# Optimization experiments

Measured on AMD Instinct MI355X. Metric: run time of the kernel, lower is better.

The kernel has to match this reference:

```python
import jax, jax.numpy as jnp
from jax import lax

D_MODEL = 2048
BATCH = 1
SEQ = 16384
DEPTH = 4

N_MIXERS = 2
NSA_HEADS = 16
NSA_GROUPS = 4
NSA_HEAD_DIM = 128
NSA_REP = NSA_HEADS // NSA_GROUPS
CMP_LEN = 32
CMP_STRIDE = 16
SEL_BLOCK = 64
N_SELECT = 16
WINDOW = 512
Q_BLOCK = 128
NSA_IN = NSA_HEADS * NSA_HEAD_DIM + 6 * NSA_GROUPS * NSA_HEAD_DIM + 3 * NSA_HEADS
ML_HEADS = 8
ML_V_DIM = D_MODEL // ML_HEADS
ML_QK_DIM = ML_V_DIM // 2
ML_CHUNK = 64
ML_IN = 2 * ML_HEADS * ML_QK_DIM + 2 * ML_HEADS * ML_V_DIM + 2 * ML_HEADS
D_FF = -(-8 * D_MODEL // (3 * 256)) * 256
EPS = 1e-6
NEG_INIT = -1e30


def rms_norm(x, g):
    x32 = x.astype(jnp.float32)
    y = x32 * lax.rsqrt(jnp.mean(x32 * x32, axis=-1, keepdims=True) + EPS)
    return (y * g.astype(jnp.float32)).astype(x.dtype)


def masked_softmax(s, mask):
    s = jnp.where(mask, s.astype(jnp.float32), -jnp.inf)
    m = jnp.max(s, axis=-1, keepdims=True)
    m = jnp.where(jnp.isfinite(m), m, 0.0)
    p = jnp.exp(s - m)
    return p / jnp.maximum(jnp.sum(p, axis=-1, keepdims=True), 1e-30)


def compress_kv(kv, pos, w1, b1, w2):
    B, S, G, dh = kv.shape
    n_cmp = (S - CMP_LEN) // CMP_STRIDE + 1
    idx = jnp.arange(n_cmp)[:, None] * CMP_STRIDE + jnp.arange(CMP_LEN)[None, :]
    blocks = kv[:, idx] + pos[None, None, :, None, :]
    blocks = jnp.transpose(blocks, (0, 1, 3, 2, 4)).reshape(B, n_cmp, G, CMP_LEN * dh)
    hdn = jax.nn.gelu(blocks @ w1 + b1)
    return hdn @ w2


def nsa_mixer(h, w_in, b_gate, q_g, k_g, cmp_pos, cmp_w1, cmp_b1, cmp_w2, w_out):
    B, S, _ = h.shape
    G, R, dh = NSA_GROUPS, NSA_REP, NSA_HEAD_DIM
    qd, kvd = NSA_HEADS * dh, G * dh
    proj = h @ w_in
    q = rms_norm(proj[..., :qd].reshape(B, S, G, R, dh), q_g)
    kv = proj[..., qd:qd + 6 * kvd].reshape(B, S, 6, G, dh)
    gates = jax.nn.sigmoid(proj[..., qd + 6 * kvd:] + b_gate).reshape(B, S, G, R, 3)
    k_cmp = rms_norm(compress_kv(kv[:, :, 0], cmp_pos[0], cmp_w1[0], cmp_b1[0], cmp_w2[0]), k_g[0])
    v_cmp = compress_kv(kv[:, :, 1], cmp_pos[1], cmp_w1[1], cmp_b1[1], cmp_w2[1])
    k_sel = rms_norm(kv[:, :, 2], k_g[1])
    v_sel = kv[:, :, 3]
    k_win = rms_norm(kv[:, :, 4], k_g[2])
    v_win = kv[:, :, 5]

    n_cmp = k_cmp.shape[1]
    n_sel = S // SEL_BLOCK
    k_top = min(N_SELECT, n_sel)
    cmp_start = jnp.arange(n_cmp) * CMP_STRIDE
    cmp_end = cmp_start + CMP_LEN - 1
    sel_start = jnp.arange(n_sel) * SEL_BLOCK
    overlap = ((cmp_start[:, None] < sel_start[None, :] + SEL_BLOCK)
               & (cmp_start[:, None] + CMP_LEN > sel_start[None, :])).astype(jnp.float32)
    ks_blk = jnp.transpose(k_sel.reshape(B, n_sel, SEL_BLOCK, G, dh), (0, 3, 1, 2, 4))
    vs_blk = jnp.transpose(v_sel.reshape(B, n_sel, SEL_BLOCK, G, dh), (0, 3, 1, 2, 4))
    kw_pad = jnp.pad(k_win, ((0, 0), (WINDOW, 0), (0, 0), (0, 0)))
    vw_pad = jnp.pad(v_win, ((0, 0), (WINDOW, 0), (0, 0), (0, 0)))
    scale = dh ** -0.5
    bi = jnp.arange(B)[:, None, None, None]
    gi = jnp.arange(G)[None, :, None, None]
    jj = jnp.arange(n_sel)

    def block(qb):
        s0 = qb * Q_BLOCK
        t = s0 + jnp.arange(Q_BLOCK)
        qx = lax.dynamic_slice_in_dim(q, s0, Q_BLOCK, axis=1)
        gx = lax.dynamic_slice_in_dim(gates, s0, Q_BLOCK, axis=1)
        s = jnp.einsum('bqgrd,bcgd->bgrqc', qx, k_cmp) * scale
        p_cmp = masked_softmax(s, cmp_end[None, :] <= t[:, None])
        o_cmp = jnp.einsum('bgrqc,bcgd->bqgrd', p_cmp.astype(v_cmp.dtype), v_cmp)
        imp = jnp.einsum('bgrqc,cj->bgqj', p_cmp, overlap)
        cur = t // SEL_BLOCK
        valid = jj[None, :] <= cur[:, None]
        forced = (jj[None, :] == 0) | (jj[None, :] == cur[:, None]) | (jj[None, :] == cur[:, None] - 1)
        score = jnp.where(valid, jnp.where(forced, jnp.inf, imp), -jnp.inf)
        top_val, top_idx = lax.top_k(score, k_top)
        blk_ok = top_val > -jnp.inf
        kg = ks_blk[bi, gi, top_idx]
        vg = vs_blk[bi, gi, top_idx]
        s = jnp.einsum('bqgrd,bgqknd->bgrqkn', qx, kg) * scale
        key_pos = top_idx[..., None] * SEL_BLOCK + jnp.arange(SEL_BLOCK)
        smask = blk_ok[..., None] & (key_pos <= t[None, None, :, None, None])
        nk = k_top * SEL_BLOCK
        p = masked_softmax(s.reshape(B, G, R, Q_BLOCK, nk), smask.reshape(B, G, 1, Q_BLOCK, nk))
        o_sel = jnp.einsum('bgrqm,bgqmd->bqgrd', p.astype(vg.dtype), vg.reshape(B, G, Q_BLOCK, nk, dh))
        kw = lax.dynamic_slice_in_dim(kw_pad, s0, WINDOW + Q_BLOCK, axis=1)
        vw = lax.dynamic_slice_in_dim(vw_pad, s0, WINDOW + Q_BLOCK, axis=1)
        pos = s0 - WINDOW + jnp.arange(WINDOW + Q_BLOCK)
        wmask = (pos[None, :] >= 0) & (pos[None, :] <= t[:, None]) & (t[:, None] - pos[None, :] < WINDOW)
        s = jnp.einsum('bqgrd,bkgd->bgrqk', qx, kw) * scale
        p = masked_softmax(s, wmask)
        o_win = jnp.einsum('bgrqk,bkgd->bqgrd', p.astype(vw.dtype), vw)
        return gx[..., 0:1] * o_cmp + gx[..., 1:2] * o_sel + gx[..., 2:3] * o_win

    out = lax.map(block, jnp.arange(S // Q_BLOCK))
    out = jnp.moveaxis(out, 0, 1).reshape(B, S, NSA_HEADS * dh)
    return out @ w_out


def mlstm_mixer(h, w_in, b_if, out_g, w_out):
    B, S, _ = h.shape
    H, dk, dv, L = ML_HEADS, ML_QK_DIM, ML_V_DIM, ML_CHUNK
    nc = S // L
    proj = (h @ w_in).astype(jnp.float32)
    cuts = [H * dk, 2 * H * dk, 2 * H * dk + H * dv, 2 * H * dk + 2 * H * dv, 2 * H * dk + 2 * H * dv + H]
    q, k, v, o, ig, fg = jnp.split(proj, cuts, axis=-1)
    b_if = b_if.astype(jnp.float32)
    ig = ig + b_if[:H]
    lf = jax.nn.log_sigmoid(fg + b_if[H:])

    def chunks(a, d):
        return jnp.transpose(a.reshape(B, nc, L, H, d), (1, 0, 3, 2, 4))

    qc = chunks(q, dk)
    kc = chunks(k * dk ** -0.5, dk)
    vc = chunks(v, dv)
    igc = jnp.transpose(ig.reshape(B, nc, L, H), (1, 0, 3, 2))
    lfc = jnp.transpose(lf.reshape(B, nc, L, H), (1, 0, 3, 2))
    tril = jnp.tril(jnp.ones((L, L), dtype=bool))

    def step(carry, xs):
        C, n, m = carry
        qx, kx, vx, ix, fx = xs
        b = jnp.cumsum(fx, axis=-1)
        D = jnp.where(tril, b[..., :, None] - b[..., None, :] + ix[..., None, :], -jnp.inf)
        m_inter = b + m[..., None]
        m_t = jnp.maximum(m_inter, jnp.max(D, axis=-1))
        A = jnp.exp(D - m_t[..., None]) * jnp.einsum('bhtd,bhsd->bhts', qx, kx)
        dec = jnp.exp(m_inter - m_t)
        num = jnp.einsum('bhts,bhsv->bhtv', A, vx) + dec[..., None] * jnp.einsum('bhtd,bhdv->bhtv', qx, C)
        den = jnp.sum(A, axis=-1) + dec * jnp.einsum('bhtd,bhd->bht', qx, n)
        hx = num / jnp.maximum(jnp.abs(den), jnp.exp(-m_t))[..., None]
        b_last = b[..., -1]
        g = b_last[..., None] - b + ix
        m_new = jnp.maximum(b_last + m, jnp.max(g, axis=-1))
        w = jnp.exp(g - m_new[..., None])
        cd = jnp.exp(b_last + m - m_new)
        C = cd[..., None, None] * C + jnp.einsum('bhs,bhsd,bhsv->bhdv', w, kx, vx)
        n = cd[..., None] * n + jnp.einsum('bhs,bhsd->bhd', w, kx)
        return (C, n, m_new), hx

    init = (jnp.zeros((B, H, dk, dv), jnp.float32), jnp.zeros((B, H, dk), jnp.float32),
            jnp.full((B, H), NEG_INIT, jnp.float32))
    _, hs = lax.scan(step, init, (qc, kc, vc, igc, lfc))
    hs = jnp.transpose(hs, (1, 0, 3, 2, 4)).reshape(B, S, H, dv)
    hs = rms_norm(hs, out_g.reshape(H, dv)).reshape(B, S, H * dv)
    y = jax.nn.sigmoid(o) * hs
    return y.astype(h.dtype) @ w_out


def swiglu(h, wg, wu, wd):
    return (jax.nn.silu(h @ wg) * (h @ wu)) @ wd


def setup_inputs(seed: int = 0) -> dict:
    key = jax.random.key(seed)
    ks = jax.random.split(key, 24)
    n_nsa = sum(1 for i in range(DEPTH) if i % N_MIXERS == 0)
    n_ml = sum(1 for i in range(DEPTH) if i % N_MIXERS == 1)
    dh = NSA_HEAD_DIM
    f32 = jnp.float32

    def nrm(k, shape, scale):
        return jax.random.normal(k, shape, f32) * scale

    f_bias = jnp.linspace(3.0, 6.0, ML_HEADS, dtype=f32)
    b_if = jnp.concatenate([nrm(ks[14], (n_ml, ML_HEADS), 0.1),
                            f_bias[None, :] + nrm(ks[15], (n_ml, ML_HEADS), 0.1)], axis=-1)
    return {
        'x': nrm(ks[0], (BATCH, SEQ, D_MODEL), 1.0),
        'norm_mix_g': 1.0 + nrm(ks[1], (DEPTH, D_MODEL), 0.02),
        'norm_ffn_g': 1.0 + nrm(ks[2], (DEPTH, D_MODEL), 0.02),
        'nsa_w_in': nrm(ks[3], (n_nsa, D_MODEL, NSA_IN), D_MODEL ** -0.5),
        'nsa_b_gate': nrm(ks[4], (n_nsa, 3 * NSA_HEADS), 0.1),
        'nsa_q_norm_g': 1.0 + nrm(ks[5], (n_nsa, dh), 0.02),
        'nsa_k_norm_g': 1.0 + nrm(ks[6], (n_nsa, 3, dh), 0.02),
        'nsa_cmp_pos': nrm(ks[7], (n_nsa, 2, CMP_LEN, dh), 0.1),
        'nsa_cmp_w1': nrm(ks[8], (n_nsa, 2, CMP_LEN * dh, dh), (CMP_LEN * dh) ** -0.5),
        'nsa_cmp_b1': nrm(ks[9], (n_nsa, 2, dh), 0.02),
        'nsa_cmp_w2': nrm(ks[10], (n_nsa, 2, dh, dh), dh ** -0.5),
        'nsa_w_out': nrm(ks[11], (n_nsa, NSA_HEADS * dh, D_MODEL), (NSA_HEADS * dh) ** -0.5),
        'ml_w_in': nrm(ks[12], (n_ml, D_MODEL, ML_IN), D_MODEL ** -0.5),
        'ml_b_if': b_if,
        'ml_out_norm_g': 1.0 + nrm(ks[13], (n_ml, ML_HEADS * ML_V_DIM), 0.02),
        'ml_w_out': nrm(ks[16], (n_ml, ML_HEADS * ML_V_DIM, D_MODEL), (ML_HEADS * ML_V_DIM) ** -0.5),
        'ffn_w_gate': nrm(ks[17], (DEPTH, D_MODEL, D_FF), D_MODEL ** -0.5),
        'ffn_w_up': nrm(ks[18], (DEPTH, D_MODEL, D_FF), D_MODEL ** -0.5),
        'ffn_w_down': nrm(ks[19], (DEPTH, D_FF, D_MODEL), D_FF ** -0.5),
    }


def reference(x, norm_mix_g, norm_ffn_g, nsa_w_in, nsa_b_gate, nsa_q_norm_g, nsa_k_norm_g,
              nsa_cmp_pos, nsa_cmp_w1, nsa_cmp_b1, nsa_cmp_w2, nsa_w_out,
              ml_w_in, ml_b_if, ml_out_norm_g, ml_w_out,
              ffn_w_gate, ffn_w_up, ffn_w_down):
    for i in range(DEPTH):
        j = i // N_MIXERS
        h = rms_norm(x, norm_mix_g[i])
        if i % N_MIXERS == 0:
            x = x + nsa_mixer(h, nsa_w_in[j], nsa_b_gate[j], nsa_q_norm_g[j], nsa_k_norm_g[j],
                              nsa_cmp_pos[j], nsa_cmp_w1[j], nsa_cmp_b1[j], nsa_cmp_w2[j], nsa_w_out[j])
        else:
            x = x + mlstm_mixer(h, ml_w_in[j], ml_b_if[j], ml_out_norm_g[j], ml_w_out[j])
        h = rms_norm(x, norm_ffn_g[i])
        x = x + swiglu(h, ffn_w_gate[i], ffn_w_up[i], ffn_w_down[i])
    return x
```

## Files before the change

kernel.hip:

```cpp
#include <hip/hip_runtime.h>
#include <hip/hip_cooperative_groups.h>
#include <cstdio>
#include <cstdint>
#define ONE_LAUNCH 1
namespace pg8 {
#define PG8_LAS __attribute__((address_space(3)))
typedef unsigned short bf16_t;
typedef short bf16x8 __attribute__((ext_vector_type(8)));
typedef float f32x4 __attribute__((ext_vector_type(4)));
typedef unsigned u32x4 __attribute__((ext_vector_type(4)));
constexpr int BM = 256, BK = 64, HALF = 128, HTB = HALF * BK * 2  , STAGE_BYTES = 8 * HTB, NXCD = 8, WGM = 2;

__host__ __device__ __forceinline__ int lds_byte(int r, int c) { const int st = (r >> 4) * 2 + (c >> 5), rr = r & 15, cc = c & 31, ob = rr * 64 + cc * 2; return st * 1024 + (ob ^ (((ob >> 9) & 1) << 5)); }
__host__ __device__ __forceinline__ void stage_rc(int b, int& R, int& C) { const int st = b / 1024, sb = b % 1024, swz = sb ^ (((sb >> 9) & 1) << 5); R = (st >> 1) * 16 + swz / 64; C = (st & 1) * 32 + (swz % 64) / 2; }
__host__ __device__ __forceinline__ int perm32(int rho) { const int n = rho >> 4, i = rho & 15; return 8 * (i >> 2) + 4 * n + (i & 3); }

struct Unit { int pm, pn; };
struct Gemm { const bf16_t* A; const bf16_t* Bt; int M, N, K; };

struct StaticOrder {
    int nM, nN, nwg, G, c;
    __host__ __device__ void init(int M, int N, int G_, int c_) { nM = M / BM; nN = N / BM; nwg = nM * nN; G = G_; c = c_; }
    __host__ __device__ bool next(int i, Unit& u) const {
        const long L = (long)i * G + c; if (L >= nwg) return false;
        int wgid = (int)L; { const int q = nwg / NXCD, r = nwg % NXCD, xcd = wgid % NXCD, off = wgid / NXCD; wgid = (xcd < r ? xcd * (q + 1) : r * (q + 1) + (xcd - r) * q) + off; }
        const int nig = WGM * nN, gid = wgid / nig, fm = gid * WGM, gsz = (nM - fm) < WGM ? (nM - fm) : WGM;
        u.pm = fm + ((wgid % nig) % gsz); u.pn = (wgid % nig) / gsz; return true;
    }
    __device__ __forceinline__ void a_ready(const Unit&) const {}
    __device__ __forceinline__ void done(const Unit&) const {}
};
__device__ __forceinline__ unsigned cvt_pk_bf16(float lo, float hi) { unsigned r; asm volatile("v_cvt_pk_bf16_f32 %0, %1, %2" : "=v"(r) : "v"(lo), "v"(hi)); return r; }
typedef float f32x2e __attribute__((ext_vector_type(2))); typedef __bf16 bf16x2e __attribute__((ext_vector_type(2)));
__device__ __forceinline__ unsigned pk2(float lo, float hi) { f32x2e v = {lo, hi}; bf16x2e b = __builtin_convertvector(v, bf16x2e); return __builtin_bit_cast(unsigned, b); }
struct EpiStore {
    static constexpr bool PERM = true, AFTER_DRAIN = false;
    bf16_t* O; int ldc;
    __device__ __forceinline__ void operator()(const f32x4 (&acc)[2][2][4][2], const Unit& u, int wr, int wc, int fr, int fq) const {
        const int row0 = u.pm * BM + wr * 64 + fr, col0 = u.pn * BM + wc * 32 + 8 * fq;
#pragma unroll
        for (int ai = 0; ai < 2; ++ai)
#pragma unroll
            for (int m = 0; m < 4; ++m) { bf16_t* rowp = O + (size_t)(row0 + ai * HALF + m * 16) * ldc + col0;
#pragma unroll
                for (int bj = 0; bj < 2; ++bj) { const f32x4 v0 = acc[ai][bj][m][0], v1 = acc[ai][bj][m][1];
                    u32x4 w; w.x = pk2(v0[0], v0[1]); w.y = pk2(v0[2], v0[3]); w.z = pk2(v1[0], v1[1]); w.w = pk2(v1[2], v1[3]);
                    *(u32x4*)(rowp + bj * HALF) = w; } }
    }
};
struct EpiSwiglu {
    static constexpr bool PERM = true, AFTER_DRAIN = false;
    bf16_t* H; int ldc;
    __device__ __forceinline__ void operator()(const f32x4 (&acc)[2][2][4][2], const Unit& u, int wr, int wc, int fr, int fq) const {
        const int row0 = u.pm * BM + wr * 64 + fr, col0 = u.pn * HALF + wc * 32 + 8 * fq;
#pragma unroll
        for (int ai = 0; ai < 2; ++ai)
#pragma unroll
            for (int m = 0; m < 4; ++m) { bf16_t* rowp = H + (size_t)(row0 + ai * HALF + m * 16) * ldc + col0;
                float h[8];
#pragma unroll
                for (int n = 0; n < 2; ++n)
#pragma unroll
                    for (int e = 0; e < 4; ++e) { const float g = acc[ai][0][m][n][e], up = acc[ai][1][m][n][e];
                        h[n * 4 + e] = g * up * __builtin_amdgcn_rcpf(1.0f + __builtin_amdgcn_exp2f(-1.4426950408889634f * g)); }
                u32x4 w; w.x = pk2(h[0], h[1]); w.y = pk2(h[2], h[3]); w.z = pk2(h[4], h[5]); w.w = pk2(h[6], h[7]);
                *(u32x4*)rowp = w; }
    }
};
struct EpiResid {
    static constexpr bool PERM = false, AFTER_DRAIN = false;
    float* X; int ldc;
    __device__ __forceinline__ void operator()(const f32x4 (&acc)[2][2][4][2], const Unit& u, int wr, int wc, int fr, int fq) const {
        const int row0 = u.pm * BM + wr * 64 + fr, col0 = u.pn * BM + wc * 32 + 4 * fq;
#pragma unroll
        for (int ai = 0; ai < 2; ++ai)
#pragma unroll
            for (int mp = 0; mp < 2; ++mp) {
                f32x4 pre[2][2][2];
#pragma unroll
                for (int mm = 0; mm < 2; ++mm) { const float* rowp = X + (size_t)(row0 + ai * HALF + (2 * mp + mm) * 16) * ldc + col0;
#pragma unroll
                    for (int bj = 0; bj < 2; ++bj)
#pragma unroll
                        for (int n = 0; n < 2; ++n) pre[mm][bj][n] = *(const f32x4*)(rowp + bj * HALF + n * 16); }
#pragma unroll
                for (int mm = 0; mm < 2; ++mm) { float* rowp = X + (size_t)(row0 + ai * HALF + (2 * mp + mm) * 16) * ldc + col0;
#pragma unroll
                    for (int bj = 0; bj < 2; ++bj)
#pragma unroll
                        for (int n = 0; n < 2; ++n) *(f32x4*)(rowp + bj * HALF + n * 16) = pre[mm][bj][n] + acc[ai][bj][2 * mp + mm][n]; }
                asm volatile("" ::: "memory");
            }
    }
};
template <class Epi, class Sched, bool ALIGN_EPI = false, bool SP2 = false>
__device__ __forceinline__ void gemm_phase(PG8_LAS unsigned char* lds, const Gemm g, const Sched& S, const Epi& E, int tid_in) {
    int tid_l = tid_in; asm volatile("" : "+v"(tid_l)); const int tid = tid_l, wid = __builtin_amdgcn_readfirstlane(tid >> 6), lane = tid & 63, wr = wid >> 2, wc = wid & 3, fr = lane & 15, fq = lane >> 4;
    const int K = g.K, nt = K / BK;
    unsigned voffA[2], voffB[2];
#pragma unroll
    for (int i = 0; i < 2; ++i) { int R, C; stage_rc(tid * 16 + i * 8192, R, C); const int Rb = Epi::PERM ? ((R & ~31) + perm32(R & 31)) : R;
        voffA[i] = (unsigned)(R * K + C) * 2u; voffB[i] = (unsigned)(Rb * K + C) * 2u; }
    const size_t kstep = (size_t)(BK * 2);
    const size_t hstep = (size_t)HALF * K * 2;
    const size_t tstep = 2 * hstep;
    const unsigned ldsw = (unsigned)wid * 1024u;
    const int aoff = lds_byte(wr * 64 + fr, fq * 8), boff = lds_byte(wc * 32 + fr, fq * 8);
#define PG8_SA(b, h) (((b) * 2 + (h)) * HTB)
#define PG8_SB(b, h) ((4 + (b) * 2 + (h)) * HTB)
#define PG8_STAGE(bufoff, gbase, voff) do { _Pragma("unroll") for (int _i = 0; _i < 2; ++_i) \
        __builtin_amdgcn_global_load_lds((const unsigned*)((const char*)(gbase) + (voff)[_i]), (PG8_LAS unsigned*)(lds + (bufoff) + ldsw + _i * 8192), 16, 0, 0); } while (0)
#define PG8_LDA(dst, b, h) do { _Pragma("unroll") for (int m = 0; m < 4; ++m) _Pragma("unroll") for (int k = 0; k < 2; ++k) dst[m][k] = *(const PG8_LAS bf16x8*)(lds + PG8_SA(b, h) + aoff + m * 2048 + k * 1024); } while (0)
#define PG8_LDB(dst, b, h) do { _Pragma("unroll") for (int n = 0; n < 2; ++n) _Pragma("unroll") for (int k = 0; k < 2; ++k) dst[n][k] = *(const PG8_LAS bf16x8*)(lds + PG8_SB(b, h) + boff + n * 2048 + k * 1024); } while (0)
#define PG8_MMA(ai, bj, At, Bt) do { __builtin_amdgcn_s_setprio(1); _Pragma("unroll") for (int m = 0; m < 4; ++m) _Pragma("unroll") for (int n = 0; n < 2; ++n) _Pragma("unroll") for (int k = 0; k < 2; ++k) \
        acc[ai][bj][m][n] = __builtin_amdgcn_mfma_f32_16x16x32_bf16(Bt[n][k], At[m][k], acc[ai][bj][m][n], 0, 0, 0); __builtin_amdgcn_s_setprio(0); } while (0)
#define PG8_WAIT_V(n) asm volatile("s_waitcnt vmcnt(" #n ")" ::: "memory")
#define PG8_WAIT_L(n) asm volatile("s_waitcnt lgkmcnt(" #n ")" ::: "memory")
#define PG8_BAR __builtin_amdgcn_s_barrier()
#define PG8_SCHED __builtin_amdgcn_sched_barrier(0)
    Unit cur, nxt; int ui = 0;
    if (!S.next(0, cur)) return;
    f32x4 acc[2][2][4][2];
#pragma unroll
    for (int a = 0; a < 2; ++a)
#pragma unroll
        for (int b = 0; b < 2; ++b)
#pragma unroll
            for (int m = 0; m < 4; ++m)
#pragma unroll
                for (int n = 0; n < 2; ++n) acc[a][b][m][n] = (f32x4){0.f, 0.f, 0.f, 0.f};
    bf16x8 At[4][2], B0[2][2], B1[2][2];
    const char* cA = (const char*)g.A + (size_t)cur.pm * tstep; const char* cB = (const char*)g.Bt + (size_t)cur.pn * tstep;
    S.a_ready(cur);
    if constexpr (SP2) {
        PG8_STAGE(PG8_SB(0, 0), cB, voffB); PG8_STAGE(PG8_SB(0, 1), cB + hstep, voffB); PG8_STAGE(PG8_SA(0, 0), cA, voffA); PG8_STAGE(PG8_SA(0, 1), cA + hstep, voffA);
        if (wr == 1) PG8_BAR;
        PG8_WAIT_V(2); PG8_BAR;
        PG8_STAGE(PG8_SB(1, 0), cB + kstep, voffB); PG8_STAGE(PG8_SA(1, 0), cA + kstep, voffA); PG8_STAGE(PG8_SB(1, 1), cB + hstep + kstep, voffB);
        PG8_WAIT_V(6); PG8_BAR;
    } else {
        PG8_STAGE(PG8_SB(0, 0), cB, voffB); PG8_STAGE(PG8_SA(0, 0), cA, voffA); PG8_STAGE(PG8_SB(0, 1), cB + hstep, voffB); PG8_STAGE(PG8_SA(0, 1), cA + hstep, voffA);
        if (wr == 1) PG8_BAR;
        PG8_WAIT_V(4); PG8_BAR;
// ... 36 lines not shown
            PG8_STAGE(PG8_SB(1, 1), b3 + hstep, voffB);
            PG8_WAIT_V(6); PG8_BAR; PG8_MMA(1, 1, At, B1); PG8_BAR;
            }
        }
        if constexpr (ALIGN_EPI) { if (wr == 0) PG8_BAR; }
        if constexpr (!Epi::AFTER_DRAIN) { E(acc, cur, wr, wc, fr, fq); S.done(cur); }
        if (!has_next) break;
#pragma unroll
        for (int a = 0; a < 2; ++a)
#pragma unroll
            for (int b = 0; b < 2; ++b)
#pragma unroll
                for (int m = 0; m < 4; ++m)
#pragma unroll
                    for (int n = 0; n < 2; ++n) acc[a][b][m][n] = (f32x4){0.f, 0.f, 0.f, 0.f};
        cur = nxt; cA = nA; cB = nB; ++ui;
        if constexpr (ALIGN_EPI) { if (wr == 1) PG8_BAR; }
    }
    PG8_WAIT_V(0);
    if constexpr (!ALIGN_EPI) { if (wr == 0) PG8_BAR; }
    PG8_BAR;
    if constexpr (Epi::AFTER_DRAIN) { E.fused(acc, cur, wr, wc, fr, fq, lds, wid, lane); S.done(cur); }
#undef PG8_SA
#undef PG8_SB
#undef PG8_STAGE
#undef PG8_LDA
#undef PG8_LDB
#undef PG8_MMA
#undef PG8_WAIT_V
#undef PG8_WAIT_L
#undef PG8_BAR
#undef PG8_SCHED
}
}
namespace cg = cooperative_groups;
#define LAS __attribute__((address_space(3)))
typedef unsigned short bf16_t;
typedef short bf16x8 __attribute__((ext_vector_type(8)));
typedef float f32x4 __attribute__((ext_vector_type(4)));
typedef unsigned u32x4 __attribute__((ext_vector_type(4)));
typedef unsigned u32x2 __attribute__((ext_vector_type(2)));
#define MFMA16(a, b, c) __builtin_amdgcn_mfma_f32_16x16x32_bf16((a), (b), (c), 0, 0, 0)
using pg8::pk2;

constexpr int S_ = 16384, D_ = 2048, DFF = 5632;
constexpr int NSA_N = 5376, NSA_IN = 5168, ML_N = 6400, ML_IN = 6160;
constexpr float EPS = 1e-6f;
constexpr float QSCALE = 0.08838834764831845f * 1.4426950408889634f;
constexpr float NEG = -1e30f;
constexpr int NWAVES = 8, NTHR = 512, LDS_BYTES = 147456;
constexpr int NPH = 34;

constexpr size_t MiB = 1u << 20;
constexpr size_t WS_MISC = 0, WS_FFN = 1 * MiB, WS_NSAW = 265 * MiB, WS_MLW = 329 * MiB, WS_XN = 400 * MiB, WS_PROJ = 464 * MiB, WS_EXT = 664 * MiB, WS_END = 800 * MiB;
constexpr size_t FFN_STRIDE = 66 * MiB, FFN_WD = 44 * MiB;
constexpr size_t NSAW_STRIDE = 32 * MiB, NSAW_OUT = 21 * MiB, NSAW_W1 = 29 * MiB, NSAW_W2 = 31 * MiB;
constexpr size_t MLW_STRIDE = 34 * MiB, MLW_OUT = 25 * MiB;
constexpr size_t EXT_KS = 0, EXT_KW = 16 * MiB, EXT_VTS = 32 * MiB, EXT_VTW = 48 * MiB, EXT_KC = 64 * MiB, EXT_VTC = 65 * MiB;
constexpr size_t EXT_CT = 0, EXT_NT = 128 * MiB, EXT_CI = 129 * MiB, EXT_MC = 129 * MiB + 65536;

struct Args { const float* in[19]; float* out; unsigned char* ws; int ph_lo, ph_hi; };

__device__ __forceinline__ float bf2f(unsigned short b) { return __uint_as_float(((unsigned)b) << 16); }
__device__ __forceinline__ float bflo(unsigned w) { return __uint_as_float(w << 16); }
__device__ __forceinline__ float bfhi(unsigned w) { return __uint_as_float(w & 0xffff0000u); }
__device__ __forceinline__ float wave_sum(float v) {
#pragma unroll
    for (int o = 1; o < 64; o <<= 1) v += __shfl_xor(v, o);
    return v;
}
__device__ __forceinline__ float wave_max(float v) {
#pragma unroll
    for (int o = 1; o < 64; o <<= 1) v = fmaxf(v, __shfl_xor(v, o));
    return v;
}
__device__ __forceinline__ float quad_sum(float v) {
    v += __builtin_bit_cast(float, __builtin_amdgcn_mov_dpp(__builtin_bit_cast(int, v), 0xB1, 0xF, 0xF, true));
    v += __builtin_bit_cast(float, __builtin_amdgcn_mov_dpp(__builtin_bit_cast(int, v), 0x4E, 0xF, 0xF, true));
    return v;
}
__device__ __forceinline__ float fq_sum(float v) { v += __shfl_xor(v, 16); v += __shfl_xor(v, 32); return v; }
__device__ __forceinline__ float fq_max(float v) { v = fmaxf(v, __shfl_xor(v, 16)); v = fmaxf(v, __shfl_xor(v, 32)); return v; }
__device__ __forceinline__ float ex2(float x) { return __builtin_amdgcn_exp2f(x); }
__device__ __forceinline__ float sigmoidf_(float x) { return __builtin_amdgcn_rcpf(1.0f + ex2(-1.4426950408889634f * x)); }

__device__ __forceinline__ void tr_item(const float* __restrict__ W, int K, int N, bf16_t* __restrict__ WT, int mode, int off, LAS float* scr, int item, int lane) {
    const int nblk = (N + 63) >> 6, kb = item / nblk, nb = item - kb * nblk, k0 = 64 * kb, n0 = 64 * nb;
    const int c4 = (lane & 15) * 4, nn = n0 + c4;
    f32x4 v[16];
#pragma unroll
    for (int i = 0; i < 16; ++i) { const int kk = 4 * i + (lane >> 4); v[i] = nn < N ? *(const f32x4*)(W + (size_t)(k0 + kk) * N + nn) : (f32x4){0.f, 0.f, 0.f, 0.f}; }
#pragma unroll
    for (int i = 0; i < 16; ++i) { const int kk = 4 * i + (lane >> 4); LAS float* d = scr + kk * 65 + c4; d[0] = v[i].x; d[1] = v[i].y; d[2] = v[i].z; d[3] = v[i].w; }
    asm volatile("s_waitcnt lgkmcnt(0)" ::: "memory");
    const int c = lane & 7;
#pragma unroll
    for (int j = 0; j < 8; ++j) { const int nl = (lane >> 3) + 8 * j, n = n0 + nl; const LAS float* s = scr + (8 * c) * 65 + nl;
        u32x4 o; o.x = pk2(s[0 * 65], s[1 * 65]); o.y = pk2(s[2 * 65], s[3 * 65]); o.z = pk2(s[4 * 65], s[5 * 65]); o.w = pk2(s[6 * 65], s[7 * 65]);
        const int drow = mode ? ((n >> 7) * 256 + (n & 127) + off) : (n + off);
        if (n < N) *(u32x4*)(WT + (size_t)drow * K + k0 + 8 * c) = o; }
    asm volatile("s_waitcnt lgkmcnt(0)" ::: "memory");
}
__device__ __forceinline__ void tr_matrix(const float* W, int K, int N, bf16_t* WT, int mode, int off, LAS float* scr, int gw, int NGW, int lane, int& rot) {
    const int nblk = (N + 63) >> 6, nitems = (K >> 6) * nblk;
    int first = gw - rot; if (first < 0) first += NGW;
    for (int it = first; it < nitems; it += NGW) tr_item(W, K, N, WT, mode, off, scr, it, lane);
    rot = (rot + nitems) % NGW;
}
__device__ __forceinline__ void rmsnorm_phase(const float* __restrict__ x, const float* __restrict__ g, bf16_t* __restrict__ XN, float* xcopy, int gw, int NGW, int lane) {
    for (int m = gw; m < S_; m += NGW) {
        const f32x4* xr = (const f32x4*)(x + (size_t)m * D_) + lane;
        f32x4 v[8]; float s = 0.f;
#pragma unroll
        for (int j = 0; j < 8; ++j) { v[j] = xr[64 * j]; s += (v[j].x * v[j].x + v[j].y * v[j].y) + (v[j].z * v[j].z + v[j].w * v[j].w); }
        s = wave_sum(s);
        const float rs = 1.0f / sqrtf(s * (1.0f / D_) + EPS);
        if (xcopy) {
            f32x4* xc = (f32x4*)(xcopy + (size_t)m * D_) + lane;
#pragma unroll
            for (int j = 0; j < 8; ++j) xc[64 * j] = v[j];
        }
        u32x2* o8 = (u32x2*)(XN + (size_t)m * D_) + lane;
#pragma unroll
        for (int j = 0; j < 8; ++j) { const f32x4 gg = ((const f32x4*)g)[lane + 64 * j]; u32x2 w; w.x = pk2(v[j].x * rs * gg.x, v[j].y * rs * gg.y); w.y = pk2(v[j].z * rs * gg.z, v[j].w * rs * gg.w); o8[64 * j] = w; }
    }
}

template <int NT>
__device__ __forceinline__ void gate_gemm(const bf16_t* __restrict__ XNp, const bf16_t* __restrict__ Wt, bf16_t* __restrict__ OUT, int ld, int col0, int tb, LAS unsigned char* lds, int tid, int wave, int lane) {
    const int fr = lane & 15, fq = lane >> 4, rt = wave & 3, kh = wave >> 2;
    const bf16_t* ap = XNp + (size_t)(64 * tb + 16 * rt + fr) * D_ + kh * 1024 + 8 * fq;
    const bf16_t* bp = Wt + (size_t)fr * D_ + kh * 1024 + 8 * fq;
    f32x4 acc[NT];
#pragma unroll
    for (int nt = 0; nt < NT; ++nt) acc[nt] = (f32x4){0.f, 0.f, 0.f, 0.f};
    constexpr int KB = NT == 1 ? 16 : 8;
    for (int k0 = 0; k0 < 32; k0 += KB) {
        bf16x8 a[KB], b[KB][NT];
#pragma unroll
        for (int u = 0; u < KB; ++u) {
            a[u] = *(const bf16x8*)(ap + 32 * (k0 + u));
#pragma unroll
            for (int nt = 0; nt < NT; ++nt) b[u][nt] = *(const bf16x8*)(bp + (size_t)(16 * nt) * D_ + 32 * (k0 + u));
        }
#pragma unroll
        for (int u = 0; u < KB; ++u)
#pragma unroll
            for (int nt = 0; nt < NT; ++nt) acc[nt] = MFMA16(b[u][nt], a[u], acc[nt]);
    }
    LAS float* P = (LAS float*)lds;
#pragma unroll
    for (int nt = 0; nt < NT; ++nt) *(LAS f32x4*)(P + ((kh * 64 + 16 * rt + fr) * (NT * 16) + 16 * nt + 4 * fq)) = acc[nt];
    __syncthreads();
    for (int idx = tid; idx < 64 * NT * 16; idx += NTHR) {
        const int tok = idx / (NT * 16), n = idx - tok * (NT * 16);
        const float v = P[idx] + P[64 * NT * 16 + idx];
        OUT[(size_t)(64 * tb + tok) * ld + col0 + n] = (bf16_t)(pk2(v, v) & 0xffffu);
    }
    __syncthreads();
}

__device__ __forceinline__ void nsa_prep_unit(int tb, bf16_t* PROJ, const float* qg, const float* kg, bf16_t* KS, bf16_t* KW, bf16_t* VTS, bf16_t* VTW, int tid) {
    const int sub = tid & 15;
    for (int it0 = 0; it0 < 48; it0 += 8) {
        u32x4 raw4[8];
#pragma unroll
        for (int u = 0; u < 8; ++u) {
            const int task = (it0 + u) * 32 + (tid >> 4), tok = task / 24, v = task - tok * 24, t = tb * 64 + tok;
            const int col = v < 16 ? v * 128 : v < 20 ? 2048 + (2 * 4 + (v - 16)) * 128 : 2048 + (4 * 4 + (v - 20)) * 128;
            raw4[u] = *(const u32x4*)(PROJ + (size_t)t * NSA_N + col + 8 * sub);
        }
#pragma unroll
        for (int u = 0; u < 8; ++u) {
            const int task = (it0 + u) * 32 + (tid >> 4), tok = task / 24, v = task - tok * 24, t = tb * 64 + tok;
            const float* gain; float gs = 1.0f; bf16_t* dst;
            if (v < 16) { gain = qg; gs = QSCALE; dst = PROJ + (size_t)t * NSA_N + v * 128; }
            else if (v < 20) { const int g = v - 16; gain = kg + 128; dst = KS + ((size_t)g * S_ + t) * 128; }
            else { const int g = v - 20; gain = kg + 256; dst = KW + ((size_t)g * S_ + t) * 128; }
            const u32x4 raw = raw4[u];
            float x[8] = {bflo(raw.x), bfhi(raw.x), bflo(raw.y), bfhi(raw.y), bflo(raw.z), bfhi(raw.z), bflo(raw.w), bfhi(raw.w)};
            float ss = 0.f;
#pragma unroll
            for (int e = 0; e < 8; ++e) ss += x[e] * x[e];
            ss += __shfl_xor(ss, 1); ss += __shfl_xor(ss, 2); ss += __shfl_xor(ss, 4); ss += __shfl_xor(ss, 8);
            const float rs = gs / sqrtf(ss * (1.0f / 128.0f) + EPS);
            const f32x4 g0 = *(const f32x4*)(gain + 8 * sub), g1 = *(const f32x4*)(gain + 8 * sub + 4);
            u32x4 o; o.x = pk2(x[0] * rs * g0.x, x[1] * rs * g0.y); o.y = pk2(x[2] * rs * g0.z, x[3] * rs * g0.w); o.z = pk2(x[4] * rs * g1.x, x[5] * rs * g1.y); o.w = pk2(x[6] * rs * g1.z, x[7] * rs * g1.w);
            *(u32x4*)(dst + 8 * sub) = o;
        }
    }
    for (int it0 = 0; it0 < 16; it0 += 4) {
        unsigned short e[4][8];
#pragma unroll
        for (int u = 0; u < 4; ++u) {
            const int task = (it0 + u) * 512 + tid, tile = task >> 10, rem = task & 1023, kc = rem >> 7, d = rem & 127, which = tile >> 2, g = tile & 3;
            const bf16_t* src = PROJ + (size_t)(tb * 64 + 8 * kc) * NSA_N + 2048 + ((which ? 5 : 3) * 4 + g) * 128 + d;
#pragma unroll
            for (int i = 0; i < 8; ++i) e[u][i] = src[(size_t)i * NSA_N];
        }
#pragma unroll
        for (int u = 0; u < 4; ++u) {
            const int task = (it0 + u) * 512 + tid, tile = task >> 10, rem = task & 1023, kc = rem >> 7, d = rem & 127, which = tile >> 2, g = tile & 3;
            u32x4 o; o.x = e[u][0] | ((unsigned)e[u][1] << 16); o.y = e[u][2] | ((unsigned)e[u][3] << 16); o.z = e[u][4] | ((unsigned)e[u][5] << 16); o.w = e[u][6] | ((unsigned)e[u][7] << 16);
            bf16_t* VT = which ? VTW : VTS;
            *(u32x4*)(VT + (((size_t)g * 256 + tb) * 128 + d) * 64 + 8 * kc) = o;
        }
    }
}

__device__ __forceinline__ float gelu_tanh(float x) {
    const float u = 0.7978845608028654f * (x + 0.044715f * x * x * x);
    const float t = 1.0f - 2.0f * __builtin_amdgcn_rcpf(1.0f + ex2(2.0f * 1.4426950408889634f * u));
// ... 626 lines not shown
        const unsigned old = xb_add(&bar[XB_XSUB(b.x)], 1u);
        const unsigned gen = old / nloc;
        if (old + 1u == (gen + 1u) * nloc) {
            __builtin_amdgcn_fence(__ATOMIC_RELEASE, "agent");
            asm volatile("s_waitcnt vmcnt(0)" ::: "memory");
            const unsigned og = xb_add(&bar[XB_TOP], 1u);
            const unsigned tg = og / nx;
            if (og + 1u == (tg + 1u) * nx) xb_add(&bar[XB_TOPGEN], 1u);
            else XB_SPIN(xb_ld(&bar[XB_TOPGEN]) == tg, bar);
            __builtin_amdgcn_fence(__ATOMIC_ACQUIRE, "agent");
            xb_add(&bar[XB_XGEN(b.x)], 1u);
            asm volatile("s_waitcnt vmcnt(0)" ::: "memory");
        } else {
            XB_SPIN(xb_ld(&bar[XB_XGEN(b.x)]) == gen, bar);
            __builtin_amdgcn_fence(__ATOMIC_ACQUIRE, "agent");
            asm volatile("s_waitcnt vmcnt(0)" ::: "memory");
        }
    }
    __syncthreads();
}

#ifndef REP_UP
#define REP_UP 1
#endif
#ifndef REP_P0
#define REP_P0 1
#endif
#ifndef REP_CMP
#define REP_CMP 1
#endif
#ifndef REP_ATTN
#define REP_ATTN 1
#endif
#ifndef REP_MLL
#define REP_MLL 1
#endif
#ifndef REP_MLO
#define REP_MLO 1
#endif
__global__ void __launch_bounds__(NTHR, 2) fwd_kernel(Args args) {
    extern __shared__ __attribute__((aligned(16))) unsigned char lds_raw[];
    LAS unsigned char* lds = (LAS unsigned char*)lds_raw;
    cg::grid_group grid = cg::this_grid();
    volatile LAS unsigned* bar_st = (volatile LAS unsigned*)(lds + LDS_BYTES - 64);
    if (threadIdx.x == 0) { bar_st[0] = 0u; bar_st[1] = 0u; }
    __syncthreads();
    XcdBarrier xbar; xbar.bar = (unsigned*)(args.ws + WS_MISC); xbar.x = 0; xbar.st = nullptr;
    if (args.ph_hi - args.ph_lo > 1) xbar = xcd_barrier_post((unsigned*)(args.ws + WS_MISC), bar_st);
    const int wave0 = __builtin_amdgcn_readfirstlane((int)(threadIdx.x >> 6));
    const int G0 = gridDim.x, bid0 = blockIdx.x;
    const int lo = args.ph_lo, hi = args.ph_hi;
#define X (args.out)
#define XN ((bf16_t*)(ws + WS_XN))
#define Yb ((bf16_t*)(ws + WS_XN))
#define PROJ ((bf16_t*)(ws + WS_PROJ))
#define Hb ((bf16_t*)(ws + WS_PROJ))
#define nb (ws + WS_NSAW + j * NSAW_STRIDE)
#define mb (ws + WS_MLW + j * MLW_STRIDE)
#define KS ((bf16_t*)(ws + WS_EXT + EXT_KS))
#define KW ((bf16_t*)(ws + WS_EXT + EXT_KW))
#define VTS ((bf16_t*)(ws + WS_EXT + EXT_VTS))
#define VTW ((bf16_t*)(ws + WS_EXT + EXT_VTW))
#define KC ((bf16_t*)(ws + WS_EXT + EXT_KC))
#define VTC ((bf16_t*)(ws + WS_EXT + EXT_VTC))
#define CT ((bf16_t*)(ws + WS_EXT + EXT_CT))
#define NT ((float*)(ws + WS_EXT + EXT_NT))
#define CI ((float*)(ws + WS_EXT + EXT_CI))
#define MC ((float*)(ws + WS_EXT + EXT_MC))
#define bif (args.in[13] + j * 16)
    int ph = 0;
#define PHASE_BEGIN if (lo <= ph && ph < hi) { int bid = bid0, G = G0; asm volatile("" : "+s"(bid), "+s"(G)); const int NGW = G * NWAVES; int tid = wave0 * 64 + (int)__builtin_amdgcn_mbcnt_hi(~0u, __builtin_amdgcn_mbcnt_lo(~0u, 0u)); asm volatile("" : "+v"(tid)); const int lane = tid & 63; const int wave = __builtin_amdgcn_readfirstlane(tid >> 6); const int gw = bid * NWAVES + wave; unsigned char* ws = args.ws; asm volatile("" : "+s"(ws));
#define PHASE_END if (ph + 1 < hi) { if (hi == 0x7fffffff) grid.sync(); else xcd_barrier(xbar); } } ++ph;

    PHASE_BEGIN
    {
        LAS float* scr = (LAS float*)(lds + wave * 17408);
        for (int rep_ = 0; rep_ < REP_P0; ++rep_) {
        int rot = 0;
#pragma unroll 1
        for (int l = 0; l < 4; ++l) {
            bf16_t* wgu = (bf16_t*)(ws + WS_FFN + l * FFN_STRIDE); bf16_t* wd = (bf16_t*)(ws + WS_FFN + l * FFN_STRIDE + FFN_WD);
            tr_matrix(args.in[16] + (size_t)l * D_ * DFF, D_, DFF, wgu, 1, 0, scr, gw, NGW, lane, rot);
            tr_matrix(args.in[17] + (size_t)l * D_ * DFF, D_, DFF, wgu, 1, 128, scr, gw, NGW, lane, rot);
            tr_matrix(args.in[18] + (size_t)l * DFF * D_, DFF, D_, wd, 0, 0, scr, gw, NGW, lane, rot);
        }
#pragma unroll 1
        for (int j = 0; j < 2; ++j) {
            tr_matrix(args.in[3] + (size_t)j * D_ * NSA_IN, D_, NSA_IN, (bf16_t*)nb, 0, 0, scr, gw, NGW, lane, rot);
            tr_matrix(args.in[11] + (size_t)j * D_ * D_, D_, D_, (bf16_t*)(nb + NSAW_OUT), 0, 0, scr, gw, NGW, lane, rot);
            tr_matrix(args.in[8] + (size_t)(j * 2 + 0) * 4096 * 128, 4096, 128, (bf16_t*)(nb + NSAW_W1), 0, 0, scr, gw, NGW, lane, rot);
            tr_matrix(args.in[8] + (size_t)(j * 2 + 1) * 4096 * 128, 4096, 128, (bf16_t*)(nb + NSAW_W1) + 128 * 4096, 0, 0, scr, gw, NGW, lane, rot);
            tr_matrix(args.in[10] + (size_t)(j * 2 + 0) * 128 * 128, 128, 128, (bf16_t*)(nb + NSAW_W2), 0, 0, scr, gw, NGW, lane, rot);
            tr_matrix(args.in[10] + (size_t)(j * 2 + 1) * 128 * 128, 128, 128, (bf16_t*)(nb + NSAW_W2) + 128 * 128, 0, 0, scr, gw, NGW, lane, rot);
            tr_matrix(args.in[12] + (size_t)j * D_ * ML_IN, D_, ML_IN, (bf16_t*)mb, 0, 0, scr, gw, NGW, lane, rot);
            tr_matrix(args.in[15] + (size_t)j * D_ * D_, D_, D_, (bf16_t*)(mb + MLW_OUT), 0, 0, scr, gw, NGW, lane, rot);
        }
        }
        rmsnorm_phase(args.in[0], args.in[1], XN, X, gw, NGW, lane);
    }
    PHASE_END

#pragma unroll 1
    for (int i = 0; i < 4; ++i) {
        const int j = i >> 1;
        if (i > 0) {
            PHASE_BEGIN
            rmsnorm_phase(X, args.in[1] + i * D_, XN, nullptr, gw, NGW, lane);
            PHASE_END
        }
        if ((i & 1) == 0) {
            PHASE_BEGIN
            for (int tb = bid; tb < 256; tb += G) gate_gemm<3>(XN, (const bf16_t*)nb + (size_t)5120 * D_, PROJ, NSA_N, 5120, tb, lds, tid, wave, lane);
            { pg8::Gemm g{XN, (const bf16_t*)nb, S_, 5120, D_}; pg8::StaticOrder So; So.init(S_, 5120, G, bid); pg8::EpiStore E{PROJ, NSA_N};
              pg8::gemm_phase<pg8::EpiStore, pg8::StaticOrder, true, true>(lds, g, So, E, tid); }
            PHASE_END
            PHASE_BEGIN
            for (int tb = bid; tb < 256; tb += G) nsa_prep_unit(tb, PROJ, args.in[5] + j * 128, args.in[6] + j * 384, KS, KW, VTS, VTW, tid);
            for (int rep_ = 0; rep_ < REP_CMP; ++rep_)
            for (int task = bid; task < 256; task += G)
                nsa_compress_unit(task, PROJ, args.in[7] + (size_t)j * 2 * 32 * 128, (const bf16_t*)(nb + NSAW_W1), args.in[9] + j * 256, (const bf16_t*)(nb + NSAW_W2), args.in[6] + j * 384, KC, VTC, lds, tid, wave, lane);
            PHASE_END
            PHASE_BEGIN
            for (int rep_ = 0; rep_ < REP_ATTN; ++rep_)
            for (int task = bid; task < 1024; task += G) {
                const int k = task >> 8, bb = task & 255, xg = bb & 3, half = (bb >> 2) & 1, wi = bb >> 3;
                const int qb = half == 0 ? (k == 0 ? wi : k == 1 ? 127 - wi : k == 2 ? 128 + wi : 255 - wi) : (k == 0 ? 32 + wi : k == 1 ? 95 - wi : k == 2 ? 160 + wi : 223 - wi);
                nsa_attn_wg(qb, xg, PROJ, args.in[4] + j * 48, KC, VTC, KS, VTS, KW, VTW, Yb, lds, tid, wave, lane);
            }
            PHASE_END
            PHASE_BEGIN
            { pg8::Gemm g{Yb, (const bf16_t*)(nb + NSAW_OUT), S_, D_, D_}; pg8::StaticOrder So; So.init(S_, D_, G, bid); pg8::EpiResid E{X, D_};
              pg8::gemm_phase<pg8::EpiResid, pg8::StaticOrder, true, true>(lds, g, So, E, tid); }
            PHASE_END
        } else {
            PHASE_BEGIN
            for (int tb = bid; tb < 256; tb += G) gate_gemm<1>(XN, (const bf16_t*)mb + (size_t)6144 * D_, PROJ, ML_N, 6144, tb, lds, tid, wave, lane);
            { pg8::Gemm g{XN, (const bf16_t*)mb, S_, 6144, D_}; pg8::StaticOrder So; So.init(S_, 6144, G, bid); pg8::EpiStore E{PROJ, ML_N};
              pg8::gemm_phase<pg8::EpiStore, pg8::StaticOrder, true, true>(lds, g, So, E, tid); }
            PHASE_END
            PHASE_BEGIN
            ml_local_phase(bid, G, PROJ, bif, CT, NT, CI, lds, tid, wave, lane);
            PHASE_END
            PHASE_BEGIN
            for (int u = bid; u < 256; u += G) ml_scan_unit(u, CT, NT, CI, MC, lds, tid);
            PHASE_END
            PHASE_BEGIN
            for (int rep_ = 0; rep_ < REP_MLO; ++rep_)
            for (int u = bid; u < 2048; u += G) ml_out_unit(u, PROJ, bif, args.in[14] + j * D_, CT, NT, MC, Yb, lds, tid, wave, lane);
            PHASE_END
            PHASE_BEGIN
            { pg8::Gemm g{Yb, (const bf16_t*)(mb + MLW_OUT), S_, D_, D_}; pg8::StaticOrder So; So.init(S_, D_, G, bid); pg8::EpiResid E{X, D_};
              pg8::gemm_phase<pg8::EpiResid, pg8::StaticOrder, true, true>(lds, g, So, E, tid); }
            PHASE_END
        }
        PHASE_BEGIN
        rmsnorm_phase(X, args.in[2] + i * D_, XN, nullptr, gw, NGW, lane);
        PHASE_END
        PHASE_BEGIN
        for (int rep_ = 0; rep_ < REP_UP; ++rep_)
        { pg8::Gemm g{XN, (const bf16_t*)(ws + WS_FFN + i * FFN_STRIDE), S_, 2 * DFF, D_}; pg8::StaticOrder So; So.init(S_, 2 * DFF, G, bid); pg8::EpiSwiglu E{Hb, DFF};
          pg8::gemm_phase<pg8::EpiSwiglu, pg8::StaticOrder, true, true>(lds, g, So, E, tid); }
        PHASE_END
        PHASE_BEGIN
        { pg8::Gemm g{Hb, (const bf16_t*)(ws + WS_FFN + i * FFN_STRIDE + FFN_WD), S_, D_, DFF}; pg8::StaticOrder So; So.init(S_, D_, G, bid); pg8::EpiResid E{X, D_};
          pg8::gemm_phase<pg8::EpiResid, pg8::StaticOrder, true, true>(lds, g, So, E, tid); }
        PHASE_END
    }
}

#ifndef ONE_LAUNCH
#define ONE_LAUNCH 0
#endif
extern "C" void kernel_launch(void* const* d_in, const int* in_sizes, int n_in, void* d_out, int out_size, void* d_ws, size_t ws_size, hipStream_t stream) {
    static int grid = 0;
    if (grid == 0) {
        if (n_in != 19 || out_size != S_ * D_ || ws_size < WS_END) { fprintf(stderr, "kernel_launch: unexpected shapes n_in %d out %d ws %zu\n", n_in, out_size, ws_size); grid = -1; return; }
        int dev = 0, cus = 0, per_cu = 0;
        hipGetDevice(&dev); hipDeviceGetAttribute(&cus, hipDeviceAttributeMultiprocessorCount, dev);
        if (hipFuncSetAttribute((const void*)fwd_kernel, hipFuncAttributeMaxDynamicSharedMemorySize, LDS_BYTES) != hipSuccess) { fprintf(stderr, "kernel_launch: hipFuncSetAttribute failed\n"); grid = -1; return; }
        if (hipOccupancyMaxActiveBlocksPerMultiprocessor(&per_cu, (const void*)fwd_kernel, NTHR, LDS_BYTES) != hipSuccess || per_cu < 1) { fprintf(stderr, "kernel_launch: occupancy query says %d\n", per_cu); per_cu = 1; }
        (void)hipGetLastError();
        grid = cus;
        if (grid != 256) fprintf(stderr, "kernel_launch: %d CUs\n", grid);
    }
    if (grid < 0) return;
    Args a{};
    for (int i = 0; i < 19; ++i) a.in[i] = (const float*)d_in[i];
    a.out = (float*)d_out; a.ws = (unsigned char*)d_ws;
#if ONE_LAUNCH
    if (hipMemsetAsync((char*)d_ws + WS_MISC, 0, 16384, stream) != hipSuccess) { fprintf(stderr, "kernel_launch: memset failed\n"); return; }
    a.ph_lo = 0; a.ph_hi = NPH;
    void* kargs[] = {&a};
    hipError_t e = hipLaunchCooperativeKernel((const void*)fwd_kernel, dim3(grid), dim3(NTHR), kargs, LDS_BYTES, stream);
    if (e != hipSuccess) fprintf(stderr, "cooperative launch failed: %s (grid %d)\n", hipGetErrorString(e), grid);
#else
    for (int p = 0; p < NPH; ++p) {
        a.ph_lo = p; a.ph_hi = p + 1;
        hipLaunchKernelGGL(fwd_kernel, dim3(grid), dim3(NTHR), LDS_BYTES, stream, a);
    }
#endif
}
```

Before: 9.234 ms.

## Keep residual stream in bf16 workspace between layers instead of fp32 output

```diff
diff --git a/kernel.hip b/kernel.hip
--- a/kernel.hip
+++ b/kernel.hip
@@ -31,7 +31,7 @@
     __device__ __forceinline__ void done(const Unit&) const {}
 };
 __device__ __forceinline__ unsigned cvt_pk_bf16(float lo, float hi) { unsigned r; asm volatile("v_cvt_pk_bf16_f32 %0, %1, %2" : "=v"(r) : "v"(lo), "v"(hi)); return r; }
-typedef float f32x2e __attribute__((ext_vector_type(2))); typedef __bf16 bf16x2e __attribute__((ext_vector_type(2)));
+typedef float f32x2e __attribute__((ext_vector_type(2))); typedef unsigned u32x2e __attribute__((ext_vector_type(2))); typedef __bf16 bf16x2e __attribute__((ext_vector_type(2)));
 __device__ __forceinline__ unsigned pk2(float lo, float hi) { f32x2e v = {lo, hi}; bf16x2e b = __builtin_convertvector(v, bf16x2e); return __builtin_bit_cast(unsigned, b); }
 struct EpiStore {
     static constexpr bool PERM = true, AFTER_DRAIN = false;
@@ -69,7 +69,7 @@
 };
 struct EpiResid {
     static constexpr bool PERM = false, AFTER_DRAIN = false;
-    float* X; int ldc;
+    const float* Xf_in; bf16_t* Xb; float* Xf_out; int ldc;
     __device__ __forceinline__ void operator()(const f32x4 (&acc)[2][2][4][2], const Unit& u, int wr, int wc, int fr, int fq) const {
         const int row0 = u.pm * BM + wr * 64 + fr, col0 = u.pn * BM + wc * 32 + 4 * fq;
 #pragma unroll
@@ -78,17 +78,22 @@
             for (int mp = 0; mp < 2; ++mp) {
                 f32x4 pre[2][2][2];
 #pragma unroll
-                for (int mm = 0; mm < 2; ++mm) { const float* rowp = X + (size_t)(row0 + ai * HALF + (2 * mp + mm) * 16) * ldc + col0;
+                for (int mm = 0; mm < 2; ++mm) { const size_t off = (size_t)(row0 + ai * HALF + (2 * mp + mm) * 16) * ldc + col0;
 #pragma unroll
                     for (int bj = 0; bj < 2; ++bj)
 #pragma unroll
-                        for (int n = 0; n < 2; ++n) pre[mm][bj][n] = *(const f32x4*)(rowp + bj * HALF + n * 16); }
-#pragma unroll
-                for (int mm = 0; mm < 2; ++mm) { float* rowp = X + (size_t)(row0 + ai * HALF + (2 * mp + mm) * 16) * ldc + col0;
+                        for (int n = 0; n < 2; ++n) {
+                            if (Xf_in) pre[mm][bj][n] = *(const f32x4*)(Xf_in + off + bj * HALF + n * 16);
+                            else { const u32x2e w = *(const u32x2e*)(Xb + off + bj * HALF + n * 16);
+                                   pre[mm][bj][n] = (f32x4){__uint_as_float(w.x << 16), __uint_as_float(w.x & 0xffff0000u), __uint_as_float(w.y << 16), __uint_as_float(w.y & 0xffff0000u)}; } } }
+#pragma unroll
+                for (int mm = 0; mm < 2; ++mm) { const size_t off = (size_t)(row0 + ai * HALF + (2 * mp + mm) * 16) * ldc + col0;
 #pragma unroll
                     for (int bj = 0; bj < 2; ++bj)
 #pragma unroll
-                        for (int n = 0; n < 2; ++n) *(f32x4*)(rowp + bj * HALF + n * 16) = pre[mm][bj][n] + acc[ai][bj][2 * mp + mm][n]; }
+                        for (int n = 0; n < 2; ++n) { const f32x4 v = pre[mm][bj][n] + acc[ai][bj][2 * mp + mm][n];
+                            u32x2e w; w.x = pk2(v[0], v[1]); w.y = pk2(v[2], v[3]); *(u32x2e*)(Xb + off + bj * HALF + n * 16) = w;
+                            if (Xf_out) *(f32x4*)(Xf_out + off + bj * HALF + n * 16) = v; } }
                 asm volatile("" ::: "memory");
             }
     }
@@ -231,7 +236,7 @@
 constexpr int NPH = 34;
 
 constexpr size_t MiB = 1u << 20;
-constexpr size_t WS_MISC = 0, WS_FFN = 1 * MiB, WS_NSAW = 265 * MiB, WS_MLW = 329 * MiB, WS_XN = 400 * MiB, WS_PROJ = 464 * MiB, WS_EXT = 664 * MiB, WS_END = 800 * MiB;
+constexpr size_t WS_MISC = 0, WS_FFN = 1 * MiB, WS_NSAW = 265 * MiB, WS_MLW = 329 * MiB, WS_XN = 400 * MiB, WS_PROJ = 464 * MiB, WS_EXT = 664 * MiB, WS_XB = 800 * MiB, WS_END = 864 * MiB;
 constexpr size_t FFN_STRIDE = 66 * MiB, FFN_WD = 44 * MiB;
 constexpr size_t NSAW_STRIDE = 32 * MiB, NSAW_OUT = 21 * MiB, NSAW_W1 = 29 * MiB, NSAW_W2 = 31 * MiB;
 constexpr size_t MLW_STRIDE = 34 * MiB, MLW_OUT = 25 * MiB;
@@ -313,17 +318,16 @@
     f32x4 acc[NT];
 #pragma unroll
     for (int nt = 0; nt < NT; ++nt) acc[nt] = (f32x4){0.f, 0.f, 0.f, 0.f};
-    constexpr int KB = NT == 1 ? 16 : 8;
-    for (int k0 = 0; k0 < 32; k0 += KB) {
-        bf16x8 a[KB], b[KB][NT];
-#pragma unroll
-        for (int u = 0; u < KB; ++u) {
+    for (int k0 = 0; k0 < 32; k0 += 4) {
+        bf16x8 a[4], b[4][NT];
+#pragma unroll
+        for (int u = 0; u < 4; ++u) {
             a[u] = *(const bf16x8*)(ap + 32 * (k0 + u));
 #pragma unroll
             for (int nt = 0; nt < NT; ++nt) b[u][nt] = *(const bf16x8*)(bp + (size_t)(16 * nt) * D_ + 32 * (k0 + u));
         }
 #pragma unroll
-        for (int u = 0; u < KB; ++u)
+        for (int u = 0; u < 4; ++u)
 #pragma unroll
             for (int nt = 0; nt < NT; ++nt) acc[nt] = MFMA16(b[u][nt], a[u], acc[nt]);
     }
@@ -337,6 +341,25 @@
         OUT[(size_t)(64 * tb + tok) * ld + col0 + n] = (bf16_t)(pk2(v, v) & 0xffffu);
     }
     __syncthreads();
+}
+
+__device__ __forceinline__ void rmsnorm_bf16_phase(const bf16_t* __restrict__ x, const float* __restrict__ g, bf16_t* __restrict__ XN, int gw, int NGW, int lane) {
+    for (int m = gw; m < S_; m += NGW) {
+        const u32x4* xr = (const u32x4*)(x + (size_t)m * D_) + lane;
+        u32x4 v[4]; float s = 0.f;
+#pragma unroll
+        for (int j = 0; j < 4; ++j) v[j] = xr[64 * j];
+#pragma unroll
+        for (int j = 0; j < 4; ++j) { const float a0 = bflo(v[j].x), a1 = bfhi(v[j].x), a2 = bflo(v[j].y), a3 = bfhi(v[j].y), a4 = bflo(v[j].z), a5 = bfhi(v[j].z), a6 = bflo(v[j].w), a7 = bfhi(v[j].w);
+            s += ((a0 * a0 + a1 * a1) + (a2 * a2 + a3 * a3)) + ((a4 * a4 + a5 * a5) + (a6 * a6 + a7 * a7)); }
+        s = wave_sum(s);
+        const float rs = 1.0f / sqrtf(s * (1.0f / D_) + EPS);
+        u32x4* o = (u32x4*)(XN + (size_t)m * D_) + lane;
+#pragma unroll
+        for (int j = 0; j < 4; ++j) { const f32x4 g0 = ((const f32x4*)g)[2 * (lane + 64 * j)], g1 = ((const f32x4*)g)[2 * (lane + 64 * j) + 1];
+            u32x4 w; w.x = pk2(bflo(v[j].x) * rs * g0.x, bfhi(v[j].x) * rs * g0.y); w.y = pk2(bflo(v[j].y) * rs * g0.z, bfhi(v[j].y) * rs * g0.w);
+            w.z = pk2(bflo(v[j].z) * rs * g1.x, bfhi(v[j].z) * rs * g1.y); w.w = pk2(bflo(v[j].w) * rs * g1.z, bfhi(v[j].w) * rs * g1.w); o[64 * j] = w; }
+    }
 }
 
 __device__ __forceinline__ void nsa_prep_unit(int tb, bf16_t* PROJ, const float* qg, const float* kg, bf16_t* KS, bf16_t* KW, bf16_t* VTS, bf16_t* VTW, int tid) {
@@ -1069,6 +1092,7 @@
     const int lo = args.ph_lo, hi = args.ph_hi;
 #define X (args.out)
 #define XN ((bf16_t*)(ws + WS_XN))
+#define XBS ((bf16_t*)(ws + WS_XB))
 #define Yb ((bf16_t*)(ws + WS_XN))
 #define PROJ ((bf16_t*)(ws + WS_PROJ))
 #define Hb ((bf16_t*)(ws + WS_PROJ))
@@ -1113,7 +1137,7 @@
             tr_matrix(args.in[15] + (size_t)j * D_ * D_, D_, D_, (bf16_t*)(mb + MLW_OUT), 0, 0, scr, gw, NGW, lane, rot);
         }
         }
-        rmsnorm_phase(args.in[0], args.in[1], XN, X, gw, NGW, lane);
+        rmsnorm_phase(args.in[0], args.in[1], XN, nullptr, gw, NGW, lane);
     }
     PHASE_END
 
@@ -1122,7 +1146,7 @@
         const int j = i >> 1;
         if (i > 0) {
             PHASE_BEGIN
-            rmsnorm_phase(X, args.in[1] + i * D_, XN, nullptr, gw, NGW, lane);
+            rmsnorm_bf16_phase(XBS, args.in[1] + i * D_, XN, gw, NGW, lane);
             PHASE_END
         }
         if ((i & 1) == 0) {
@@ -1146,7 +1170,7 @@
             }
             PHASE_END
             PHASE_BEGIN
-            { pg8::Gemm g{Yb, (const bf16_t*)(nb + NSAW_OUT), S_, D_, D_}; pg8::StaticOrder So; So.init(S_, D_, G, bid); pg8::EpiResid E{X, D_};
+            { pg8::Gemm g{Yb, (const bf16_t*)(nb + NSAW_OUT), S_, D_, D_}; pg8::StaticOrder So; So.init(S_, D_, G, bid); pg8::EpiResid E{i == 0 ? args.in[0] : (const float*)nullptr, XBS, nullptr, D_};
               pg8::gemm_phase<pg8::EpiResid, pg8::StaticOrder, true, true>(lds, g, So, E, tid); }
             PHASE_END
         } else {
@@ -1166,12 +1190,12 @@
             for (int u = bid; u < 2048; u += G) ml_out_unit(u, PROJ, bif, args.in[14] + j * D_, CT, NT, MC, Yb, lds, tid, wave, lane);
             PHASE_END
             PHASE_BEGIN
-            { pg8::Gemm g{Yb, (const bf16_t*)(mb + MLW_OUT), S_, D_, D_}; pg8::StaticOrder So; So.init(S_, D_, G, bid); pg8::EpiResid E{X, D_};
+            { pg8::Gemm g{Yb, (const bf16_t*)(mb + MLW_OUT), S_, D_, D_}; pg8::StaticOrder So; So.init(S_, D_, G, bid); pg8::EpiResid E{nullptr, XBS, nullptr, D_};
               pg8::gemm_phase<pg8::EpiResid, pg8::StaticOrder, true, true>(lds, g, So, E, tid); }
             PHASE_END
         }
         PHASE_BEGIN
-        rmsnorm_phase(X, args.in[2] + i * D_, XN, nullptr, gw, NGW, lane);
+        rmsnorm_bf16_phase(XBS, args.in[2] + i * D_, XN, gw, NGW, lane);
         PHASE_END
         PHASE_BEGIN
         for (int rep_ = 0; rep_ < REP_UP; ++rep_)
@@ -1179,7 +1203,7 @@
           pg8::gemm_phase<pg8::EpiSwiglu, pg8::StaticOrder, true, true>(lds, g, So, E, tid); }
         PHASE_END
         PHASE_BEGIN
-        { pg8::Gemm g{Hb, (const bf16_t*)(ws + WS_FFN + i * FFN_STRIDE + FFN_WD), S_, D_, DFF}; pg8::StaticOrder So; So.init(S_, D_, G, bid); pg8::EpiResid E{X, D_};
+        { pg8::Gemm g{Hb, (const bf16_t*)(ws + WS_FFN + i * FFN_STRIDE + FFN_WD), S_, D_, DFF}; pg8::StaticOrder So; So.init(S_, D_, G, bid); pg8::EpiResid E{nullptr, XBS, i == 3 ? X : (float*)nullptr, D_};
           pg8::gemm_phase<pg8::EpiResid, pg8::StaticOrder, true, true>(lds, g, So, E, tid); }
         PHASE_END
     }
```

Result: no change. 9.065 ms (-1.8%).
